# Kernel optimization log

Measured on AMD Instinct MI355X. Metric: run time of the kernel, lower is better.

The kernel has to match this reference:

```python
import math
import jax
import jax.numpy as jnp
from jax import lax

D_MODEL = 1024
BATCH = 32
SEQ = 256
DEPTH = 4
DEC_BATCH = 2
DEC_SEQ = 2048
PAST_LEN = 512

GRID_W = 64
ROPE_THETA = 10000.0
Q_BLOCK = 128
EPS = 1e-6
N_BRANCH = 4
BRANCH_W = D_MODEL // 4
FNET_GROUPS = 4
FNET_GW = BRANCH_W // FNET_GROUPS
GQA_HEADS = 4
GQA_KV_HEADS = 2
GQA_HEAD_DIM = BRANCH_W // GQA_HEADS
DIFF_HEADS = 4
DIFF_V_DIM = BRANCH_W // DIFF_HEADS
DIFF_QK_DIM = DIFF_V_DIM // 2
SGU_GROUPS = 4
SGU_CHUNK = 128
SGU_GW = BRANCH_W // SGU_GROUPS
D_FF = 4 * D_MODEL
N_MOD = 6

_IN_SPLITS = (
    BRANCH_W,
    GQA_HEADS * GQA_HEAD_DIM,
    GQA_KV_HEADS * GQA_HEAD_DIM,
    GQA_KV_HEADS * GQA_HEAD_DIM,
    DIFF_HEADS * 2 * DIFF_QK_DIM,
    DIFF_HEADS * 2 * DIFF_QK_DIM,
    DIFF_HEADS * DIFF_V_DIM,
    BRANCH_W,
    BRANCH_W,
)
IN_W = sum(_IN_SPLITS)


def _rms_norm(x, g):
    xf = x.astype(jnp.float32)
    y = xf * lax.rsqrt(jnp.mean(xf * xf, axis=-1, keepdims=True) + EPS)
    return (y * g.astype(jnp.float32)).astype(x.dtype)


def _split_cols(proj):
    idx = []
    acc = 0
    for s in _IN_SPLITS[:-1]:
        acc += s
        idx.append(acc)
    return jnp.split(proj, idx, axis=-1)


def _axial_rope(length, dim):
    rows = length // GRID_W
    row = jnp.repeat(jnp.arange(rows, dtype=jnp.float32), GRID_W)
    col = jnp.tile(jnp.arange(GRID_W, dtype=jnp.float32), rows)
    quarter = dim // 4
    inv = ROPE_THETA ** (-jnp.arange(quarter, dtype=jnp.float32) / quarter)
    ang = jnp.concatenate([row[:, None] * inv, col[:, None] * inv], axis=-1)
    return jnp.cos(ang), jnp.sin(ang)


def _apply_rope(x, cos, sin):
    half = x.shape[-1] // 2
    shape = (1, x.shape[1]) + (1,) * (x.ndim - 3) + (half,)
    c = cos.reshape(shape)
    s = sin.reshape(shape)
    xf = x.astype(jnp.float32)
    x1, x2 = xf[..., :half], xf[..., half:]
    return jnp.concatenate([x1 * c - x2 * s, x1 * s + x2 * c], axis=-1).astype(x.dtype)


def _gqa_attention(q, k, v):
    b, sq, h, dh = q.shape
    hkv = k.shape[2]
    g = h // hkv
    nb = sq // Q_BLOCK
    scale = 1.0 / math.sqrt(dh)
    qb = q.reshape(b, nb, Q_BLOCK, hkv, g, dh).transpose(1, 0, 2, 3, 4, 5)

    def one_block(qblk):
        s = jnp.einsum("bqkgd,bskd->bkgqs", qblk, k, preferred_element_type=jnp.float32) * scale
        p = jax.nn.softmax(s, axis=-1).astype(v.dtype)
        return jnp.einsum("bkgqs,bskd->bqkgd", p, v)

    o = lax.map(one_block, qb)
    return o.transpose(1, 0, 2, 3, 4, 5).reshape(b, sq, h * dh)


def _diff_attention(q, k, v, lam):
    b, sq, h, _, dq = q.shape
    nb = sq // Q_BLOCK
    scale = 1.0 / math.sqrt(dq)
    qb = q.reshape(b, nb, Q_BLOCK, h, 2, dq).transpose(1, 0, 2, 3, 4, 5)

    def one_block(qblk):
        s = jnp.einsum("bqhmd,bshmd->bhmqs", qblk, k, preferred_element_type=jnp.float32) * scale
        p = jax.nn.softmax(s, axis=-1)
        w = (p[:, :, 0] - lam * p[:, :, 1]).astype(v.dtype)
        return jnp.einsum("bhqs,bshd->bqhd", w, v)

    o = lax.map(one_block, qb)
    return o.transpose(1, 0, 2, 3, 4).reshape(b, sq, h, v.shape[-1])


def _mixer(h, lp, lam, lam_scale, ctx):
    b, length, _ = h.shape
    a, bq, bk, bv, cq, ck, cv, du, dv = _split_cols(h @ lp["w_in"])

    af = a.reshape(b, length, FNET_GROUPS, FNET_GW).astype(jnp.float32)
    af = jnp.fft.fft2(af, axes=(1, 3), norm="ortho").real
    out_a = af.astype(h.dtype).reshape(b, length, BRANCH_W) @ lp["w_fourier"]

    bq = _rms_norm(bq.reshape(b, length, GQA_HEADS, GQA_HEAD_DIM), lp["q_norm_g"])
    bk = _rms_norm(bk.reshape(b, length, GQA_KV_HEADS, GQA_HEAD_DIM), lp["k_norm_g"])
    bv = bv.reshape(b, length, GQA_KV_HEADS, GQA_HEAD_DIM)
    cq = cq.reshape(b, length, DIFF_HEADS, 2, DIFF_QK_DIM)
    ck = ck.reshape(b, length, DIFF_HEADS, 2, DIFF_QK_DIM)
    cv = cv.reshape(b, length, DIFF_HEADS, DIFF_V_DIM)

    if ctx is None:
        new_kv = (bk, bv, ck, cv)
        kb, vb, kc, vc = bk, bv, ck, cv
    else:
        new_kv = None
        cos_b, sin_b = _axial_rope(length, GQA_HEAD_DIM)
        cos_c, sin_c = _axial_rope(length, DIFF_QK_DIM)
        bq = _apply_rope(bq, cos_b, sin_b)
        bk = _apply_rope(bk, cos_b, sin_b)
        cq = _apply_rope(cq, cos_c, sin_c)
        ck = _apply_rope(ck, cos_c, sin_c)
        ctx_bk, ctx_bv, ctx_ck, ctx_cv = ctx
        kb = jnp.concatenate([ctx_bk, bk], axis=1)
        vb = jnp.concatenate([ctx_bv, bv], axis=1)
        kc = jnp.concatenate([ctx_ck, ck], axis=1)
        vc = jnp.concatenate([ctx_cv, cv], axis=1)

    out_b = _gqa_attention(bq, kb, vb)
    oc = _diff_attention(cq, kc, vc, lam)
    out_c = (_rms_norm(oc, lp["diff_norm_g"]) * lam_scale).reshape(b, length, BRANCH_W)

    du = jax.nn.gelu(du)
    dv = _rms_norm(jax.nn.gelu(dv), lp["sgu_norm_g"])
    dv = dv.reshape(b, length // SGU_CHUNK, SGU_CHUNK, SGU_GROUPS, SGU_GW)
    s = jnp.einsum("gqp,bnpgc->bnqgc", lp["w_spatial"], dv) + lp["b_spatial"].T[None, None, :, :, None]
    out_d = du * s.reshape(b, length, BRANCH_W)

    branches = jnp.stack([out_a, out_b, out_c, out_d], axis=2)
    bproj = jnp.einsum("blnc,ncd->blnd", branches, lp["w_branch"])
    gates = jax.nn.sigmoid(h @ lp["w_gate"]).reshape(b, length, N_BRANCH, D_MODEL)
    merged = jnp.sum(gates * bproj, axis=2)
    return merged @ lp["w_out"], new_kv


def _block(x, cond, lp, lam, lam_scale, ctx):
    mod = (jax.nn.silu(cond) @ lp["w_ada"] + lp["b_ada"])[:, None, :]
    sh1, sc1, g1, sh2, sc2, g2 = jnp.split(mod, N_MOD, axis=-1)
    h = _rms_norm(x, lp["norm1_g"]) * (1 + sc1) + sh1
    m, new_kv = _mixer(h, lp, lam, lam_scale, ctx)
    x = x + g1 * m
    h = _rms_norm(x, lp["norm2_g"]) * (1 + sc2) + sh2
    f = jnp.square(jax.nn.relu(h @ lp["w_mlp1"])) @ lp["w_mlp2"]
    return x + g2 * f, new_kv


def setup_inputs(seed: int = 0) -> dict:
    key = jax.random.key(seed)
    ks = jax.random.split(key, 32)
    f32 = jnp.float32

    def nrm(k, shape, scale):
        return jax.random.normal(k, shape, f32) * scale

    def gain(k, shape):
        return 1.0 + 0.01 * jax.random.normal(k, shape, f32)

    return {
        "x_prompt": nrm(ks[0], (BATCH, SEQ, D_MODEL), 1.0),
        "x_sample": nrm(ks[1], (DEC_BATCH, DEC_SEQ, D_MODEL), 1.0),
        "c": nrm(ks[2], (DEC_BATCH, D_MODEL), 1.0),
        "cache_gqa_k": nrm(ks[3], (DEC_BATCH, DEPTH, PAST_LEN, GQA_KV_HEADS, GQA_HEAD_DIM), 1.0),
        "cache_gqa_v": nrm(ks[4], (DEC_BATCH, DEPTH, PAST_LEN, GQA_KV_HEADS, GQA_HEAD_DIM), 1.0),
        "cache_diff_k": nrm(ks[5], (DEC_BATCH, DEPTH, PAST_LEN, DIFF_HEADS, 2, DIFF_QK_DIM), 1.0),
        "cache_diff_v": nrm(ks[6], (DEC_BATCH, DEPTH, PAST_LEN, DIFF_HEADS, DIFF_V_DIM), 1.0),
        "c_ctx": nrm(ks[7], (D_MODEL,), 1.0),
        "w_ada": nrm(ks[8], (DEPTH, D_MODEL, N_MOD * D_MODEL), 0.5 * D_MODEL ** -0.5),
        "b_ada": nrm(ks[9], (DEPTH, N_MOD * D_MODEL), 0.01),
        "norm1_g": gain(ks[10], (DEPTH, D_MODEL)),
        "norm2_g": gain(ks[11], (DEPTH, D_MODEL)),
        "w_in": nrm(ks[12], (DEPTH, D_MODEL, IN_W), D_MODEL ** -0.5),
        "w_fourier": nrm(ks[13], (DEPTH, BRANCH_W, BRANCH_W), BRANCH_W ** -0.5),
        "q_norm_g": gain(ks[14], (DEPTH, GQA_HEAD_DIM)),
        "k_norm_g": gain(ks[15], (DEPTH, GQA_HEAD_DIM)),
        "lambda_q1": nrm(ks[16], (DEPTH, DIFF_QK_DIM), 0.1),
        "lambda_k1": nrm(ks[17], (DEPTH, DIFF_QK_DIM), 0.1),
        "lambda_q2": nrm(ks[18], (DEPTH, DIFF_QK_DIM), 0.1),
        "lambda_k2": nrm(ks[19], (DEPTH, DIFF_QK_DIM), 0.1),
        "diff_norm_g": gain(ks[20], (DEPTH, DIFF_V_DIM)),
        "sgu_norm_g": gain(ks[21], (DEPTH, BRANCH_W)),
        "w_spatial": nrm(ks[22], (DEPTH, SGU_GROUPS, SGU_CHUNK, SGU_CHUNK), SGU_CHUNK ** -0.5),
        "b_spatial": nrm(ks[23], (DEPTH, SGU_GROUPS, SGU_CHUNK), 0.01),
        "w_gate": nrm(ks[24], (DEPTH, D_MODEL, N_BRANCH * D_MODEL), D_MODEL ** -0.5),
        "w_branch": nrm(ks[25], (DEPTH, N_BRANCH, BRANCH_W, D_MODEL), BRANCH_W ** -0.5),
        "w_out": nrm(ks[26], (DEPTH, D_MODEL, D_MODEL), D_MODEL ** -0.5),
        "w_mlp1": nrm(ks[27], (DEPTH, D_MODEL, D_FF), D_MODEL ** -0.5),
        "w_mlp2": nrm(ks[28], (DEPTH, D_FF, D_MODEL), D_FF ** -0.5),
        "final_norm_g": gain(ks[29], (D_MODEL,)),
    }


def reference(x_prompt, x_sample, c, cache_gqa_k, cache_gqa_v, cache_diff_k, cache_diff_v,
              c_ctx, w_ada, b_ada, norm1_g, norm2_g, w_in, w_fourier, q_norm_g, k_norm_g,
              lambda_q1, lambda_k1, lambda_q2, lambda_k2, diff_norm_g, sgu_norm_g,
              w_spatial, b_spatial, w_gate, w_branch, w_out, w_mlp1, w_mlp2, final_norm_g):
    xp = x_prompt
    xs = x_sample
    cond_ctx = c_ctx[None, :]
    gk, gv, dk, dv = [], [], [], []
    for l in range(DEPTH):
        lp = {
            "w_ada": w_ada[l], "b_ada": b_ada[l], "norm1_g": norm1_g[l], "norm2_g": norm2_g[l],
            "w_in": w_in[l], "w_fourier": w_fourier[l], "q_norm_g": q_norm_g[l],
            "k_norm_g": k_norm_g[l], "diff_norm_g": diff_norm_g[l], "sgu_norm_g": sgu_norm_g[l],
            "w_spatial": w_spatial[l], "b_spatial": b_spatial[l], "w_gate": w_gate[l],
            "w_branch": w_branch[l], "w_out": w_out[l], "w_mlp1": w_mlp1[l], "w_mlp2": w_mlp2[l],
        }
        lam_init = 0.8 - 0.6 * math.exp(-0.3 * l)
        lam = (jnp.exp(jnp.sum(lambda_q1[l].astype(jnp.float32) * lambda_k1[l].astype(jnp.float32)))
               - jnp.exp(jnp.sum(lambda_q2[l].astype(jnp.float32) * lambda_k2[l].astype(jnp.float32)))
               + lam_init)
        lam_scale = 1.0 - lam_init
        xp, (bk, bv, ck, cv) = _block(xp, cond_ctx, lp, lam, lam_scale, None)
        gk.append(bk)
        gv.append(bv)
        dk.append(ck)
        dv.append(cv)
        ctx = (cache_gqa_k[:, l], cache_gqa_v[:, l], cache_diff_k[:, l], cache_diff_v[:, l])
        xs, _ = _block(xs, c, lp, lam, lam_scale, ctx)
    y_prompt = _rms_norm(xp, final_norm_g)
    y_sample = _rms_norm(xs, final_norm_g)
    new_gqa_k = jnp.stack(gk, axis=1)
    new_gqa_v = jnp.stack(gv, axis=1)
    new_diff_k = jnp.stack(dk, axis=1)
    new_diff_v = jnp.stack(dv, axis=1)
    return (y_prompt, y_sample, new_gqa_k, new_gqa_v, new_diff_k, new_diff_v)
```

## Files before the change

kernel.hip:

```cpp
#include <hip/hip_runtime.h>
#include <hip/hip_cooperative_groups.h>
#include <cstdio>
#include <cstdint>
namespace cg = cooperative_groups;

#define LAS __attribute__((address_space(3)))
#define DI __device__ __forceinline__
typedef unsigned short bf16_t;
typedef short bf16x8 __attribute__((ext_vector_type(8)));
typedef short s16x4 __attribute__((ext_vector_type(4)));
typedef float f32x4 __attribute__((ext_vector_type(4)));
typedef float f32x16 __attribute__((ext_vector_type(16)));
typedef unsigned u32x4 __attribute__((ext_vector_type(4)));
typedef unsigned u32x2 __attribute__((ext_vector_type(2)));
typedef __bf16 bf16x2_t __attribute__((ext_vector_type(2)));
typedef float f32x2_t __attribute__((ext_vector_type(2)));

constexpr int T = 12288, TC = 8192, DM = 1024, NPROJ = 1792;
constexpr int NWAVES = 8;
constexpr float EPS = 1e-6f;

constexpr size_t MiB = 1u << 20;
constexpr size_t CTL_BYTES = 1 * MiB;
constexpr size_t CTL_CTR = 0;
// ... 476 lines not shown
        const int idx = (ctx ? it : it - 256) * 64 + lane;
        const int L = ctx ? 256 : 2048, c8n = ctx ? 64 : 512;
        const int j = idx / c8n, kk0 = (idx % c8n) * 8;
        const float sc = ctx ? 0.0625f : 0.022097086912079608f;
        float f[8];
#pragma unroll
        for (int e = 0; e < 8; ++e) { const int kk = kk0 + e, part = kk >= L, k = kk & (L - 1), mm = (j * k) & (L - 1);
            const float a = (float)(2 * mm) / (float)L; f[e] = (part ? -sinpif(a) : cospif(a)) * sc; }
        *(u32x4*)((bf16_t*)(ws + (ctx ? WS_FCTX : WS_FLAT)) + (size_t)j * (2 * L) + kk0) = pack8(f);
    }
    if (common && blockIdx.x == 0 && TIDX < 4) {
        const int l = TIDX; float s1 = 0.f, s2 = 0.f;
        for (int i = 0; i < 32; ++i) { s1 += p.in[16][l * 32 + i] * p.in[17][l * 32 + i]; s2 += p.in[18][l * 32 + i] * p.in[19][l * 32 + i]; }
        const float lam_init = 0.8f - 0.6f * expf(-0.3f * (float)l);
        ((float*)(ws + CTL_LAM))[l] = expf(s1) - expf(s2) + lam_init;
    }
}

DI void norm_phase(const Params& p, int l, int which) {
    const int tid_ = opaque_v(TIDX), lane = tid_ & 63, wave = __builtin_amdgcn_readfirstlane(tid_ >> 6), gw = blockIdx.x * NWAVES + wave, NGW = gridDim.x * NWAVES;
    unsigned char* ws = p.ws;
    constexpr int KR = 3;
    const float* gg = (which == 0 ? p.in[10] + l * 1024 : which == 1 ? p.in[11] + l * 1024 : p.in[29]);
    for (int row0 = gw; row0 < T; row0 += KR * NGW) {
        f32x4 v[KR][4]; float ss[KR];
#pragma unroll
        for (int k = 0; k < KR; ++k) { const int row = row0 + k * NGW < T ? row0 + k * NGW : row0;
            const float* xr = (l == 0 && which == 0) ? (row < TC ? p.in[0] + (size_t)row * 1024 : p.in[1] + (size_t)(row - TC) * 1024) : p.out + (size_t)row * 1024;
#pragma unroll
            for (int j = 0; j < 4; ++j) v[k][j] = *(const f32x4*)(xr + 4 * lane + 256 * j); }
#pragma unroll
        for (int k = 0; k < KR; ++k) { float s_ = 0.f;
#pragma unroll
            for (int j = 0; j < 4; ++j) s_ += (v[k][j].x * v[k][j].x + v[k][j].y * v[k][j].y) + (v[k][j].z * v[k][j].z + v[k][j].w * v[k][j].w);
            ss[k] = s_; }
#pragma unroll
        for (int o = 1; o < 64; o <<= 1) {
#pragma unroll
            for (int k = 0; k < KR; ++k) ss[k] += __shfl_xor(ss[k], o); }
#pragma unroll
        for (int k = 0; k < KR; ++k) {
            const int row = row0 + k * NGW;
            if (row >= T) break;
            const float rms = rsqrtf(ss[k] * (1.f / 1024.f) + EPS);
            if (which < 2) {
                const int mi = row < TC ? 0 : 1 + ((row - TC) >> 11);
                const float* md = (const float*)(ws + CTL_MOD) + (size_t)(l * 3 + mi) * 6144;
                const float* shp = md + (which == 0 ? 0 : 3072); const float* scp = md + (which == 0 ? 1024 : 4096);
                bf16_t* o = (bf16_t*)(ws + WS_H) + (size_t)row * 1024;
#pragma unroll
                for (int j = 0; j < 4; ++j) { const int c = 4 * lane + 256 * j; const f32x4 g = *(const f32x4*)(gg + c), sc = *(const f32x4*)(scp + c), sh = *(const f32x4*)(shp + c);
                    const f32x4 y = v[k][j] * rms * g * (sc + 1.f) + sh;
                    u32x2 w; w.x = cvtpk(y.x, y.y); w.y = cvtpk(y.z, y.w); *(u32x2*)(o + c) = w; }
            } else {
                float* o = p.out + (size_t)row * 1024;
#pragma unroll
                for (int j = 0; j < 4; ++j) { const int c = 4 * lane + 256 * j; const f32x4 g = *(const f32x4*)(gg + c); *(f32x4*)(o + c) = v[k][j] * rms * g; }
            }
        }
    }
}

template <int N> DI void load_bf(const bf16_t* src, float* v) {
#pragma unroll
    for (int j = 0; j < N / 8; ++j) unpack8(*(const u32x4*)(src + 8 * j), v + 8 * j);
}
template <int N> DI void load_f32(const float* src, float* v) {
#pragma unroll
    for (int j = 0; j < N / 4; ++j) { const f32x4 w = *(const f32x4*)(src + 4 * j); v[4 * j] = w[0]; v[4 * j + 1] = w[1]; v[4 * j + 2] = w[2]; v[4 * j + 3] = w[3]; }
}
template <int N> DI void store_bf(bf16_t* dst, const float* v) {
#pragma unroll
    for (int j = 0; j < N / 8; ++j) *(u32x4*)(dst + 8 * j) = pack8(v + 8 * j);
}
template <int N> DI void store_f32(float* dst, const float* v) {
#pragma unroll
    for (int j = 0; j < N / 4; ++j) *(f32x4*)(dst + 4 * j) = (f32x4){v[4 * j], v[4 * j + 1], v[4 * j + 2], v[4 * j + 3]};
}
template <int N> DI void store_tr(bf16_t* dst, size_t stride, const float* v) {
#pragma unroll
    for (int d = 0; d < N; d += 2) { const unsigned w = cvtpk(v[d], v[d + 1]); dst[(size_t)d * stride] = (bf16_t)(w & 0xffffu); dst[(size_t)(d + 1) * stride] = (bf16_t)(w >> 16); }
}
template <int N> DI void store_kfrag(bf16_t* base, int key, const float* v) {
    const int tile = key >> 5, r = key & 31;
#pragma unroll
    for (int s = 0; s < N / 16; ++s)
#pragma unroll
        for (int h = 0; h < 2; ++h) *(u32x4*)(base + ((size_t)((tile * (N / 16) + s) * 64 + h * 32 + r)) * 8) = pack8(v + 16 * s + 8 * h);
}
DI void store_vfrag(bf16_t* base, int key, const float* v) {
    const int tile = key >> 5, sp = (key >> 4) & 1, kk = key & 15, h = (kk >> 2) & 1, j = ((kk >> 3) << 2) | (kk & 3);
    bf16_t* b0 = base + ((size_t)(tile * 4 + sp) * 64 + h * 32) * 8 + j;
#pragma unroll
    for (int d = 0; d < 64; d += 2) { const unsigned w = cvtpk(v[d], v[d + 1]);
        b0[(size_t)((d >> 5) * 2 * 64 + (d & 31)) * 8] = (bf16_t)(w & 0xffffu); b0[(size_t)((d >> 5) * 2 * 64 + ((d + 1) & 31)) * 8] = (bf16_t)(w >> 16); }
}
template <int N> DI void rms_scale(float* v, const float* g) {
    float ss = 0.f;
#pragma unroll
    for (int d = 0; d < N; ++d) ss += v[d] * v[d];
    const float r = rsqrtf(ss * (1.f / N) + EPS);
#pragma unroll
    for (int d = 0; d < N; ++d) v[d] = v[d] * r * g[d];
}
template <int N> DI void rope(float* v, int pos) {
#pragma unroll
    for (int i0 = 0; i0 < N / 2; i0 += 8) {
        const int pk = opaque_v(pos);
        const float frow = (float)(pk >> 6), fcol = (float)(pk & 63);
#pragma unroll
        for (int i = i0; i < i0 + 8; ++i) {
            const int q = i % (N / 4);
            const float inv = exp2f(-(float)q * (13.287712379549449f / (float)(N / 4)));
            const float ang = (i < N / 4 ? frow : fcol) * inv;
            const float c = __cosf(ang), s = __sinf(ang);
            const float x1 = v[i], x2 = v[i + N / 2];
            v[i] = x1 * c - x2 * s; v[i + N / 2] = x1 * s + x2 * c;
        }
    }
}

DI void pp_phase(const Params& p, int l) {
    const int tid_ = opaque_v(TIDX), lane = tid_ & 63, wave = __builtin_amdgcn_readfirstlane(tid_ >> 6), gw = blockIdx.x * NWAVES + wave, NGW = gridDim.x * NWAVES;
    unsigned char* ws = p.ws;
    const bf16_t* proj = (const bf16_t*)(ws + WS_PROJ);
    unsigned char* att = ws + WS_ATT;
    constexpr int NT_ITEMS = 192 * 29, NC_ITEMS = 16 * 16;
    for (int it = gw; it < NT_ITEMS + NC_ITEMS; it += NGW) {
        if (it < NT_ITEMS) {
            const int tile = it / 29, task = it % 29, t = tile * 64 + lane;
            const bool ctx = t < TC;
            const int b = ctx ? (t >> 8) : ((t - TC) >> 11), s = ctx ? (t & 255) : ((t - TC) & 2047);
            const bf16_t* prow = proj + (size_t)t * NPROJ;
            if (task < 4) {
                float v[64]; load_bf<64>(prow + task * 64, v);
                rms_scale<64>(v, p.in[14] + l * 64);
                if (!ctx) rope<64>(v, s);
                store_bf<64>((bf16_t*)(att + A_QB) + (size_t)t * 256 + task * 64, v);
            } else if (task < 6) {
                const int hk = task - 4;
                float v[64]; load_bf<64>(prow + 256 + hk * 64, v);
                rms_scale<64>(v, p.in[15] + l * 64);
                if (ctx) { store_f32<64>(p.out + O_GK + ((size_t)((b * 4 + l) * 256 + s) * 2 + hk) * 64, v);
                           store_kfrag<64>((bf16_t*)(att + A_KBC) + (size_t)(b * 2 + hk) * 256 * 64, s, v); }
                else { rope<64>(v, s); store_kfrag<64>((bf16_t*)(att + A_KBL) + (size_t)(b * 2 + hk) * 2560 * 64, 512 + s, v); }
            } else if (task < 8) {
                const int hk = task - 6;
                float v[64]; load_bf<64>(prow + 384 + hk * 64, v);
                if (ctx) { store_f32<64>(p.out + O_GV + ((size_t)((b * 4 + l) * 256 + s) * 2 + hk) * 64, v);
                           store_vfrag((bf16_t*)(att + A_VBC) + (size_t)(b * 2 + hk) * 64 * 256, s, v); }
                else store_vfrag((bf16_t*)(att + A_VBL) + (size_t)(b * 2 + hk) * 64 * 2560, 512 + s, v);
            } else if (task < 16) {
                const int hm = task - 8;
                (void)hm;
            } else if (task < 24) {
                const int hm = task - 16;
                float v[32]; load_bf<32>(prow + 768 + hm * 32, v);
                if (ctx) { store_f32<32>(p.out + O_DK + ((size_t)((b * 4 + l) * 256 + s) * 8 + hm) * 32, v);
                           store_kfrag<32>((bf16_t*)(att + A_KCC) + (size_t)(b * 8 + hm) * 256 * 32, s, v); }
                else { rope<32>(v, s); store_kfrag<32>((bf16_t*)(att + A_KCL) + (size_t)(b * 8 + hm) * 2560 * 32, 512 + s, v); }
            } else if (task < 28) {
                const int h = task - 24;
                float v[64]; load_bf<64>(prow + 1024 + h * 64, v);
                if (ctx) { store_f32<64>(p.out + O_DV + ((size_t)((b * 4 + l) * 256 + s) * 4 + h) * 64, v);
                           store_vfrag((bf16_t*)(att + A_VCC) + (size_t)(b * 4 + h) * 64 * 256, s, v); }
                else store_vfrag((bf16_t*)(att + A_VCL) + (size_t)(b * 4 + h) * 64 * 2560, 512 + s, v);
            } else {
                float ss = 0.f;
#pragma unroll 1
                for (int jb = 0; jb < 32; jb += 8) {
                    u32x4 rw[8];
#pragma unroll
                    for (int j = 0; j < 8; ++j) rw[j] = *(const u32x4*)(prow + 1536 + 8 * (jb + j));
#pragma unroll
                    for (int j = 0; j < 8; ++j) { float v[8]; unpack8(rw[j], v);
#pragma unroll
                        for (int e = 0; e < 8; ++e) ss += v[e] * v[e]; }
                }
                const float r = rsqrtf(ss * (1.f / 256.f) + EPS);
                const int chunk = t >> 7, pp = t & 127;
                const float* sg = p.in[21] + l * 256;
                bf16_t* dvt = (bf16_t*)(ws + WS_DVT);
#pragma unroll 1
                for (int jb = 0; jb < 32; jb += 8) {
                    u32x4 rw[8];
#pragma unroll
                    for (int j = 0; j < 8; ++j) rw[j] = *(const u32x4*)(prow + 1536 + 8 * (jb + j));
                    const int g = jb >> 3;
                    bf16_t* d0 = dvt + ((size_t)((g >> 1) * 6144 + chunk * 64) * 256 + (g & 1) * 128 + pp);
#pragma unroll
                    for (int j = 0; j < 8; ++j) { float v[8]; unpack8(rw[j], v);
                        const f32x4 s0 = *(const f32x4*)(sg + 8 * (jb + j)), s1 = *(const f32x4*)(sg + 8 * (jb + j) + 4);
                        const float sv[8] = {s0.x, s0.y, s0.z, s0.w, s1.x, s1.y, s1.z, s1.w};
#pragma unroll
                        for (int e = 0; e < 8; e += 2) { const int c = 8 * j + e;
                            const unsigned w = cvtpk(v[e] * r * sv[e], v[e + 1] * r * sv[e + 1]);
                            d0[(size_t)c * 256] = (bf16_t)(w & 0xffffu); d0[(size_t)(c + 1) * 256] = (bf16_t)(w >> 16); } }
                }
            }
        } else {
            const int ci = it - NT_ITEMS, tile = ci / 16, task = ci % 16, ct = tile * 64 + lane, b = ct >> 9, pos = ct & 511;
            const size_t crow = (size_t)(b * 4 + l) * 512 + pos;
            if (task < 2) { float v[64]; load_f32<64>(p.in[3] + (crow * 2 + task) * 64, v); store_kfrag<64>((bf16_t*)(att + A_KBL) + (size_t)(b * 2 + task) * 2560 * 64, pos, v); }
            else if (task < 4) { const int hk = task - 2; float v[64]; load_f32<64>(p.in[4] + (crow * 2 + hk) * 64, v); store_vfrag((bf16_t*)(att + A_VBL) + (size_t)(b * 2 + hk) * 64 * 2560, pos, v); }
            else if (task < 12) { const int hm = task - 4; float v[32]; load_f32<32>(p.in[5] + (crow * 8 + hm) * 32, v); store_kfrag<32>((bf16_t*)(att + A_KCL) + (size_t)(b * 8 + hm) * 2560 * 32, pos, v); }
            else { const int h = task - 12; float v[64]; load_f32<64>(p.in[6] + (crow * 4 + h) * 64, v); store_vfrag((bf16_t*)(att + A_VCL) + (size_t)(b * 4 + h) * 64 * 2560, pos, v); }
        }
    }
}

#define MFMA32(a, b, c) __builtin_amdgcn_mfma_f32_32x32x16_bf16((a), (b), (c), 0, 0, 0)
template <int DQK, int NMAP>
DI void attn_core(const bf16_t* Q, int ldq, const bf16_t* K, size_t kmapstride, const bf16_t* VT, int kb, int ke, float cs, f32x16 (&o)[NMAP][2], float (&mrun)[NMAP], float (&lrun)[NMAP], int lane) {
    constexpr int NS = DQK / 16;
    const int r = lane & 31, h = lane >> 5;
    bf16x8 qf[NMAP][NS];
#pragma unroll
    for (int mp = 0; mp < NMAP; ++mp)
#pragma unroll
        for (int s = 0; s < NS; ++s) qf[mp][s] = *(const bf16x8*)(Q + (size_t)r * ldq + mp * 32 + 16 * s + 8 * h);
#pragma unroll
    for (int mp = 0; mp < NMAP; ++mp) { mrun[mp] = -1e30f; lrun[mp] = 0.f;
#pragma unroll
        for (int i = 0; i < 16; ++i) { o[mp][0][i] = 0.f; o[mp][1][i] = 0.f; } }
    const unsigned lo16 = (unsigned)lane * 16u;
    bf16x8 Ka[NMAP][NS], Kb[NMAP][NS], Va[2][2], Vb[2][2];
    f32x16 Sx, Sy;
    bf16x8 P0a, P0b, P1a, P1b;
#define AT_LOADK(Kx, tile) do { _Pragma("unroll") for (int mp_ = 0; mp_ < NMAP; ++mp_) _Pragma("unroll") for (int s_ = 0; s_ < NS; ++s_) \
        Kx[mp_][s_] = *(const bf16x8*)((const char*)K + ((size_t)mp_ * kmapstride + (size_t)((tile) * NS + s_) * 512) * 2 + lo16); } while (0)
#define AT_LOADV(Vx, tile) do { _Pragma("unroll") for (int mt_ = 0; mt_ < 2; ++mt_) _Pragma("unroll") for (int sp_ = 0; sp_ < 2; ++sp_) \
        Vx[mt_][sp_] = *(const bf16x8*)((const char*)VT + (size_t)(((tile) * 2 + mt_) * 2 + sp_) * 1024 + lo16); } while (0)
#define AT_QK(Sd, Kx, mp) do { _Pragma("unroll") for (int i_ = 0; i_ < 16; ++i_) Sd[i_] = 0.f; _Pragma("unroll") for (int s_ = 0; s_ < NS; ++s_) Sd = MFMA32(Kx[mp][s_], qf[mp][s_], Sd); } while (0)
#define AT_PV(Pa_, Pb_, Vx, mp) do { _Pragma("unroll") for (int mt_ = 0; mt_ < 2; ++mt_) { o[mp][mt_] = MFMA32(Vx[mt_][0], Pa_, o[mp][mt_]); o[mp][mt_] = MFMA32(Vx[mt_][1], Pb_, o[mp][mt_]); } } while (0)
#define AT_SOFTMAX(S, mp, Pa_, Pb_) do { \
        float mx = fmaxf(fmaxf(S[0], S[1]), fmaxf(S[2], S[3])); \
        _Pragma("unroll") for (int i = 4; i < 16; i += 4) mx = fmaxf(mx, fmaxf(fmaxf(S[i], S[i + 1]), fmaxf(S[i + 2], S[i + 3]))); \
        { const auto sw_ = __builtin_amdgcn_permlane32_swap(__builtin_bit_cast(unsigned, mx), __builtin_bit_cast(unsigned, mx), false, false); \
          mx = fmaxf(__builtin_bit_cast(float, sw_[0]), __builtin_bit_cast(float, sw_[1])); } \
        if (__builtin_amdgcn_ballot_w64(mx > mrun[mp]) != 0ull) { \
            const float mn = fmaxf(mrun[mp], mx); \
            const float alpha = __builtin_amdgcn_exp2f((mrun[mp] - mn) * cs); \
            mrun[mp] = mn; lrun[mp] *= alpha; \
            o[mp][0] *= alpha; o[mp][1] *= alpha; \
        } \
        const float nb = mrun[mp] * cs; \
        float ps = 0.f; \
        { float pv[8]; _Pragma("unroll") for (int i = 0; i < 8; ++i) { pv[i] = __builtin_amdgcn_exp2f(S[i] * cs - nb); ps += pv[i]; } Pa_ = __builtin_bit_cast(bf16x8, pack8(pv)); } \
        { float pv[8]; _Pragma("unroll") for (int i = 0; i < 8; ++i) { pv[i] = __builtin_amdgcn_exp2f(S[8 + i] * cs - nb); ps += pv[i]; } Pb_ = __builtin_bit_cast(bf16x8, pack8(pv)); } \
        lrun[mp] += ps; \
    } while (0)
    const int t0 = kb >> 5, t1 = ke >> 5, tl = t1 - 1;
#define AT_CL(t) ((t) < tl ? (t) : tl)
    AT_LOADK(Ka, t0); AT_LOADV(Va, t0); AT_LOADK(Kb, t0 + 1); AT_LOADV(Vb, t0);
    AT_QK(Sx, Ka, 0);
    { const bf16x8 z = {0, 0, 0, 0, 0, 0, 0, 0}; P0a = z; P0b = z; P1a = z; P1b = z; }
    if constexpr (NMAP == 1) {
        AT_LOADK(Ka, AT_CL(t0 + 2));
        for (int t = t0; t < t1; t += 2) {
            AT_QK(Sy, Kb, 0); AT_LOADK(Kb, AT_CL(t + 3));
            AT_PV(P1a, P1b, Vb, 0); AT_LOADV(Vb, t + 1);
            AT_SOFTMAX(Sx, 0, P0a, P0b);
            AT_QK(Sx, Ka, 0); AT_LOADK(Ka, AT_CL(t + 4));
            AT_PV(P0a, P0b, Va, 0); AT_LOADV(Va, AT_CL(t + 2));
            AT_SOFTMAX(Sy, 0, P1a, P1b);
        }
        AT_PV(P1a, P1b, Vb, 0);
    } else {
        for (int t = t0; t < t1; t += 2) {
            AT_QK(Sy, Ka, 1); AT_LOADK(Ka, AT_CL(t + 2));
            AT_PV(P0a, P0b, Va, 0); AT_PV(P1a, P1b, Va, 1); AT_LOADV(Va, t);
            AT_SOFTMAX(Sx, 0, P0a, P0b);
            AT_QK(Sx, Kb, 0);
            AT_SOFTMAX(Sy, 1, P1a, P1b);
            AT_QK(Sy, Kb, 1); AT_LOADK(Kb, AT_CL(t + 3));
            AT_PV(P0a, P0b, Va, 0); AT_PV(P1a, P1b, Va, 1); AT_LOADV(Va, t + 1);
            AT_SOFTMAX(Sx, 0, P0a, P0b);
            AT_QK(Sx, Ka, 0);
            AT_SOFTMAX(Sy, 1, P1a, P1b);
        }
        AT_PV(P0a, P0b, Va, 0); AT_PV(P1a, P1b, Va, 1);
    }
#undef AT_LOADK
#undef AT_LOADV
#undef AT_QK
#undef AT_PV
#undef AT_SOFTMAX
#undef AT_CL
}

template <int DQK, int NMAP>
DI void attn_core_staged(const bf16_t* Q, int ldq, int rope_pos0, const bf16_t* K, size_t kmapstride, const bf16_t* VT, int half, int ntile, float cs, f32x16 (&o)[NMAP][2], float (&mrun)[NMAP], float (&lrun)[NMAP],
                         int lane, int wave, LAS unsigned char* ring) {
    constexpr int NS = DQK / 16;
    const int r = lane & 31, h = lane >> 5;
    bf16x8 qf[NMAP][NS];
#pragma unroll
    for (int mp = 0; mp < NMAP; ++mp)
#pragma unroll
        for (int s = 0; s < NS; ++s) qf[mp][s] = *(const bf16x8*)(Q + (size_t)r * ldq + mp * 32 + 16 * s + 8 * h);
    if (NMAP == 2 && rope_pos0 >= 0) {
        const int pos = (rope_pos0 + r) & 2047;
        const float fa = (float)(h ? (pos & 63) : (pos >> 6));
#pragma unroll
        for (int mp = 0; mp < NMAP; ++mp) {
            float x1[8], x2[8];
            unpack8(__builtin_bit_cast(u32x4, qf[mp][0]), x1); unpack8(__builtin_bit_cast(u32x4, qf[mp][1]), x2);
#pragma unroll
            for (int jj = 0; jj < 8; ++jj) {
                const float inv = exp2f(-(float)jj * (13.287712379549449f / 8.f));
                const float ang = fa * inv, c = __cosf(ang), sn = __sinf(ang);
                const float a = x1[jj], b = x2[jj];
                x1[jj] = a * c - b * sn; x2[jj] = a * sn + b * c;
            }
            qf[mp][0] = __builtin_bit_cast(bf16x8, pack8(x1)); qf[mp][1] = __builtin_bit_cast(bf16x8, pack8(x2));
        }
    }
#pragma unroll
    for (int mp = 0; mp < NMAP; ++mp) { mrun[mp] = -1e30f; lrun[mp] = 0.f;
#pragma unroll
        for (int i = 0; i < 16; ++i) { o[mp][0][i] = 0.f; o[mp][1][i] = 0.f; } }
    const char* src[2]; size_t tstride[2];
#pragma unroll
    for (int j = 0; j < 2; ++j) { const int pc = 2 * wave + j, hh = pc >> 3, q = pc & 7;
        if (q < 4) { const int mp = NMAP == 1 ? 0 : (q >> 1), sx = NMAP == 1 ? q : (q & 1);
            src[j] = (const char*)K + ((size_t)mp * kmapstride + (size_t)((hh * ntile) * NS + sx) * 512) * 2 + lane * 16; tstride[j] = (size_t)NS * 1024; }
        else { src[j] = (const char*)VT + (size_t)(((hh * ntile) * 2 + ((q - 4) >> 1)) * 2 + ((q - 4) & 1)) * 1024 + lane * 16; tstride[j] = 4096; } }
#define AS_ISSUE(t) do { _Pragma("unroll") for (int j_ = 0; j_ < 2; ++j_) \
        __builtin_amdgcn_global_load_lds((const unsigned*)(src[j_] + (size_t)(t) * tstride[j_]), (LAS unsigned*)(ring + ((t) & 3) * 16384 + (2 * wave + j_) * 1024), 16, 0, 0); } while (0)
    asm volatile("s_waitcnt vmcnt(0)" ::: "memory");
    AS_ISSUE(0); AS_ISSUE(1); AS_ISSUE(2);
    for (int t = 0; t < ntile; ++t) {
        asm volatile("s_waitcnt vmcnt(4)" ::: "memory");
        __builtin_amdgcn_s_barrier();
        AS_ISSUE(t + 3);
        const LAS unsigned char* sl = ring + (t & 3) * 16384 + half * 8192 + lane * 16;
        bf16x8 kf[NMAP][NS], vf[2][2];
#pragma unroll
        for (int mp = 0; mp < NMAP; ++mp)
#pragma unroll
            for (int s = 0; s < NS; ++s) kf[mp][s] = *(const LAS bf16x8*)(sl + (mp * NS + s) * 1024);
#pragma unroll
        for (int mt = 0; mt < 2; ++mt)
#pragma unroll
            for (int sp = 0; sp < 2; ++sp) vf[mt][sp] = *(const LAS bf16x8*)(sl + 4096 + (mt * 2 + sp) * 1024);
#pragma unroll
        for (int mp = 0; mp < NMAP; ++mp) {
            f32x16 S;
#pragma unroll
            for (int i = 0; i < 16; ++i) S[i] = 0.f;
#pragma unroll
            for (int s = 0; s < NS; ++s) S = MFMA32(kf[mp][s], qf[mp][s], S);
            float mx = fmaxf(fmaxf(S[0], S[1]), fmaxf(S[2], S[3]));
#pragma unroll
            for (int i = 4; i < 16; i += 4) mx = fmaxf(mx, fmaxf(fmaxf(S[i], S[i + 1]), fmaxf(S[i + 2], S[i + 3])));
            { const auto sw_ = __builtin_amdgcn_permlane32_swap(__builtin_bit_cast(unsigned, mx), __builtin_bit_cast(unsigned, mx), false, false);
              mx = fmaxf(__builtin_bit_cast(float, sw_[0]), __builtin_bit_cast(float, sw_[1])); }
            if (__builtin_amdgcn_ballot_w64(mx > mrun[mp]) != 0ull) {
                const float mn = fmaxf(mrun[mp], mx);
                const float alpha = __builtin_amdgcn_exp2f((mrun[mp] - mn) * cs);
                mrun[mp] = mn; lrun[mp] *= alpha;
                o[mp][0] *= alpha; o[mp][1] *= alpha;
            }
            const float nb = mrun[mp] * cs;
            float ps = 0.f; bf16x8 pa, pb;
            { float pv[8];
#pragma unroll
              for (int i = 0; i < 8; ++i) { pv[i] = __builtin_amdgcn_exp2f(S[i] * cs - nb); ps += pv[i]; } pa = __builtin_bit_cast(bf16x8, pack8(pv)); }
            { float pv[8];
#pragma unroll
              for (int i = 0; i < 8; ++i) { pv[i] = __builtin_amdgcn_exp2f(S[8 + i] * cs - nb); ps += pv[i]; } pb = __builtin_bit_cast(bf16x8, pack8(pv)); }
            lrun[mp] += ps;
#pragma unroll
            for (int mt = 0; mt < 2; ++mt) { o[mp][mt] = MFMA32(vf[mt][0], pa, o[mp][mt]); o[mp][mt] = MFMA32(vf[mt][1], pb, o[mp][mt]); }
        }
    }
    asm volatile("s_waitcnt vmcnt(0)" ::: "memory");
    __builtin_amdgcn_s_barrier();
#undef AS_ISSUE
}

template <int TYPE>
DI void attn_item(const Params& p, int l, int lat, int b, int head, int qt, int part, int nparts, LAS float* xch, bool combine, int lane, int wave, LAS unsigned char* lds) {
    constexpr int NMAP = TYPE == 0 ? 1 : 2;
    constexpr int DQK = TYPE == 0 ? 64 : 32;
    unsigned char* ws = p.ws;
    unsigned char* att = ws + WS_ATT;
    bf16_t* br = (bf16_t*)(ws + WS_BR);
    const int r = lane & 31, h = lane >> 5;
    const int token0 = (lat ? TC + b * 2048 : b * 256) + qt * 32;
    const int nkeys = lat ? 2560 : 256;
    const int kb = part * (nkeys / nparts), ke = kb + nkeys / nparts;
    const bf16_t *Q, *K, *VT; size_t kms = 0; float cs; int ldq = 256, rope0 = -1;
    if (TYPE == 0) {
        const int hk = head >> 1;
        Q = (const bf16_t*)(att + A_QB) + (size_t)token0 * 256 + head * 64;
        K = lat ? (const bf16_t*)(att + A_KBL) + (size_t)(b * 2 + hk) * 2560 * 64 : (const bf16_t*)(att + A_KBC) + (size_t)(b * 2 + hk) * 256 * 64;
        VT = lat ? (const bf16_t*)(att + A_VBL) + (size_t)(b * 2 + hk) * 64 * 2560 : (const bf16_t*)(att + A_VBC) + (size_t)(b * 2 + hk) * 64 * 256;
        cs = 0.125f * 1.4426950408889634f;
    } else {
        Q = (const bf16_t*)(ws + WS_PROJ) + (size_t)token0 * NPROJ + 512 + head * 64; ldq = NPROJ;
        if (lat) rope0 = (token0 - TC) & 2047;
        K = lat ? (const bf16_t*)(att + A_KCL) + (size_t)(b * 8 + head * 2) * 2560 * 32 : (const bf16_t*)(att + A_KCC) + (size_t)(b * 8 + head * 2) * 256 * 32;
        VT = lat ? (const bf16_t*)(att + A_VCL) + (size_t)(b * 4 + head) * 64 * 2560 : (const bf16_t*)(att + A_VCC) + (size_t)(b * 4 + head) * 64 * 256;
        kms = (size_t)nkeys * 32; cs = 0.17677669529663687f * 1.4426950408889634f;
    }
    f32x16 o[NMAP][2]; float mr[NMAP], lr[NMAP];
    if (combine) attn_core_staged<DQK, NMAP>(Q, ldq, rope0, K, kms, VT, part, nkeys / (32 * nparts), cs, o, mr, lr, lane, wave, lds);
    else attn_core<DQK, NMAP>(Q, ldq, K, kms, VT, kb, ke, cs, o, mr, lr, lane);
    if (combine) {
        if (part == 1) {
#pragma unroll
            for (int mp = 0; mp < NMAP; ++mp) {
#pragma unroll
                for (int mt = 0; mt < 2; ++mt)
#pragma unroll
                    for (int i = 0; i < 16; ++i) xch[((mp * 2 + mt) * 16 + i) * 64 + lane] = o[mp][mt][i];
                xch[(64 + mp * 2) * 64 + lane] = mr[mp]; xch[(65 + mp * 2) * 64 + lane] = lr[mp];
            }
        }
        __syncthreads();
        if (part == 1) return;
#pragma unroll
        for (int mp = 0; mp < NMAP; ++mp) {
            const float m2 = xch[(64 + mp * 2) * 64 + lane], l2 = xch[(65 + mp * 2) * 64 + lane];
            const float mn = fmaxf(mr[mp], m2), a1 = __builtin_amdgcn_exp2f((mr[mp] - mn) * cs), a2 = __builtin_amdgcn_exp2f((m2 - mn) * cs);
            lr[mp] = lr[mp] * a1 + l2 * a2;
#pragma unroll
            for (int mt = 0; mt < 2; ++mt)
#pragma unroll
                for (int i = 0; i < 16; ++i) o[mp][mt][i] = o[mp][mt][i] * a1 + xch[((mp * 2 + mt) * 16 + i) * 64 + lane] * a2;
        }
    }
    float ls[NMAP];
#pragma unroll
    for (int mp = 0; mp < NMAP; ++mp) ls[mp] = lr[mp] + __shfl_xor(lr[mp], 32);
    if (TYPE == 0) {
        const float inv = 1.f / ls[0];
        bf16_t* dst = br + (size_t)(token0 + r) * 1280 + 512 + head * 64;
#pragma unroll
        for (int mt = 0; mt < 2; ++mt)
#pragma unroll
            for (int g4 = 0; g4 < 4; ++g4) { u32x2 w; w.x = cvtpk(o[0][mt][4 * g4] * inv, o[0][mt][4 * g4 + 1] * inv); w.y = cvtpk(o[0][mt][4 * g4 + 2] * inv, o[0][mt][4 * g4 + 3] * inv);
                *(u32x2*)(dst + 32 * mt + 8 * g4 + 4 * h) = w; }
    } else {
        const float lam = ((const float*)(ws + CTL_LAM))[l];
        const float lam_scale = 1.f - (0.8f - 0.6f * expf(-0.3f * (float)l));
        const float i0 = 1.f / ls[0], i1 = lam / ls[NMAP - 1];
        float ss = 0.f;
#pragma unroll
        for (int mt = 0; mt < 2; ++mt)
#pragma unroll
            for (int i = 0; i < 16; ++i) { const float v = o[0][mt][i] * i0 - o[NMAP - 1][mt][i] * i1; o[0][mt][i] = v; ss += v * v; }
        ss += __shfl_xor(ss, 32);
        const float rn = rsqrtf(ss * (1.f / 64.f) + EPS) * lam_scale;
        const float* dg = p.in[20] + l * 64;
        bf16_t* dst = br + (size_t)(token0 + r) * 1280 + 768 + head * 64;
#pragma unroll
        for (int mt = 0; mt < 2; ++mt)
#pragma unroll
            for (int g4 = 0; g4 < 4; ++g4) { const int d0 = 32 * mt + 8 * g4 + 4 * h; const f32x4 g = *(const f32x4*)(dg + d0);
                u32x2 w; w.x = cvtpk(o[0][mt][4 * g4] * rn * g[0], o[0][mt][4 * g4 + 1] * rn * g[1]); w.y = cvtpk(o[0][mt][4 * g4 + 2] * rn * g[2], o[0][mt][4 * g4 + 3] * rn * g[3]);
                *(u32x2*)(dst + d0) = w; }
    }
}

DI void attn_phase(const Params& p, int l, LAS unsigned char* lds) {
    const int tid_ = opaque_v(TIDX), lane = tid_ & 63, wave = __builtin_amdgcn_readfirstlane(tid_ >> 6);
    const int bx = blockIdx.x;
    const int bb = bx - 32;
    LAS float* xch = (LAS float*)lds + (wave & 3) * (68 * 64);
    { int n0 = -1, nstep = 0, ncnt = 0;
      if (bx < 32) { n0 = bx * 8 + wave; nstep = 256; ncnt = 2; }
      else if (bb >= 160) { n0 = 512 + (bb - 160) * 8 + wave; nstep = 512; ncnt = 3; }
      if (bx < 32) {
        for (int j = 0; j < ncnt; ++j) { const int n = n0 + j * nstep, i2 = (n & 1) ? 1024 + (n >> 1) : (n >> 1);
            const int type = i2 >> 10, rem = i2 & 1023, b = rem >> 5, head = (rem >> 3) & 3, qt = rem & 7;
            if (type == 0) attn_item<0>(p, l, 0, b, head, qt, 0, 1, xch, false, lane, wave, lds);
            else attn_item<1>(p, l, 0, b, head, qt, 0, 1, xch, false, lane, wave, lds); }
        return;
      }
    }
    for (int round = 0; round < 2; ++round) {
        if (round == 1 && (bb < 128 || bb >= 160)) break;
        const int q = bb * 4 + (wave & 3);
        int type, ii;
        if (round == 0) { type = q < 512 ? 1 : 0; ii = q < 512 ? q : q - 512; }
        else { type = 0; ii = 384 + (bb - 128) * 4 + (wave & 3); }
        const int b = ii >> 8, head = (ii >> 6) & 3, qt = ii & 63;
        if (type == 0) attn_item<0>(p, l, 1, b, head, qt, wave >> 2, 2, xch, true, lane, wave, lds);
        else attn_item<1>(p, l, 1, b, head, qt, wave >> 2, 2, xch, true, lane, wave, lds);
        __syncthreads();
    }
    if (bb >= 160)
    for (int j = 0; j < 3; ++j) { const int n = 512 + (bb - 160) * 8 + wave + j * 512, i2 = (n & 1) ? 1024 + (n >> 1) : (n >> 1);
        const int type = i2 >> 10, rem = i2 & 1023, b = rem >> 5, head = (rem >> 3) & 3, qt = rem & 7;
        if (type == 0) attn_item<0>(p, l, 0, b, head, qt, 0, 1, xch, false, lane, wave, lds);
        else attn_item<1>(p, l, 0, b, head, qt, 0, 1, xch, false, lane, wave, lds);
    }
}

#define XB_TMO      128
#define XB_XCNT(j)  (256  + 64 * (j))
#define XB_XSUB(j)  (1280 + 64 * (j))
#define XB_XGEN(j)  (2304 + 64 * (j))
#define XB_TOP      3328
#define XB_TOPGEN   3392
#define XCD_BAR_WORDS 3456
#define XB_SPIN_CAP (1u << 20)
DI unsigned xb_ld(unsigned* p)              { return __hip_atomic_load(p, __ATOMIC_RELAXED, __HIP_MEMORY_SCOPE_AGENT); }
DI unsigned xb_add(unsigned* p, unsigned v) { return __hip_atomic_fetch_add(p, v, __ATOMIC_RELAXED, __HIP_MEMORY_SCOPE_AGENT); }
DI unsigned xb_xcc_id() { return (unsigned)__builtin_amdgcn_s_getreg((3 << 11) | 20) & 0xFu; }
#define XB_SPIN(cond, bar) do { unsigned _sp = 0; while (cond) { __builtin_amdgcn_s_sleep(1); \
    if ((++_sp & 255u) == 0u) { if (xb_ld(&(bar)[XB_TMO])) break; if (_sp > XB_SPIN_CAP) { atomicAdd(&(bar)[XB_TMO], 1u); break; } } } } while (0)
struct XcdBarrier { unsigned* bar; unsigned x; volatile LAS unsigned* st; };
DI XcdBarrier xcd_barrier_post(unsigned* bar, volatile LAS unsigned* st) {
    XcdBarrier b; b.bar = bar; b.x = xb_xcc_id(); b.st = st;
    if (TIDX == 0) (void)xb_add(&bar[XB_XCNT(b.x)], 1u);
    return b;
}
DI void xcd_barrier_complete(unsigned* bar, unsigned x, unsigned& nloc, unsigned& nx) {
    const unsigned G = gridDim.x * gridDim.y * gridDim.z;
    unsigned sum, cnt, mine, sp = 0u;
    for (;;) {
        sum = 0u; cnt = 0u; mine = 0u;
#pragma unroll
        for (unsigned j = 0; j < 16; ++j) { const unsigned c = xb_ld(&bar[XB_XCNT(j)]); sum += c; cnt += (c > 0u) ? 1u : 0u; mine = (j == x) ? c : mine; }
        if (sum == G) break;
        __builtin_amdgcn_s_sleep(1);
        if ((++sp & 255u) == 0u) { if (xb_ld(&bar[XB_TMO])) break; if (sp > XB_SPIN_CAP) { atomicAdd(&bar[XB_TMO], 1u); break; } }
    }
    nloc = mine > 0u ? mine : 1u; nx = cnt > 0u ? cnt : 1u;
}
DI void xcd_barrier(const XcdBarrier& b) {
    asm volatile("s_waitcnt vmcnt(0)" ::: "memory");
    __syncthreads();
    if (TIDX == 0) {
        unsigned* bar = b.bar;
        __builtin_amdgcn_s_waitcnt(0);
        unsigned nloc = b.st[0], nx = b.st[1];
        if (nloc == 0u) { xcd_barrier_complete(bar, b.x, nloc, nx); b.st[0] = nloc; b.st[1] = nx; }
        const unsigned old = xb_add(&bar[XB_XSUB(b.x)], 1u);
        const unsigned gen = old / nloc;
        if (old + 1u == (gen + 1u) * nloc) {
            __builtin_amdgcn_fence(__ATOMIC_RELEASE, "agent");
            asm volatile("s_waitcnt vmcnt(0)" ::: "memory");
            const unsigned og = xb_add(&bar[XB_TOP], 1u);
            const unsigned tg = og / nx;
            if (og + 1u == (tg + 1u) * nx) xb_add(&bar[XB_TOPGEN], 1u);
            else XB_SPIN(xb_ld(&bar[XB_TOPGEN]) == tg, bar);
            __builtin_amdgcn_fence(__ATOMIC_ACQUIRE, "agent");
            xb_add(&bar[XB_XGEN(b.x)], 1u);
            asm volatile("s_waitcnt vmcnt(0)" ::: "memory");
        } else {
            XB_SPIN(xb_ld(&bar[XB_XGEN(b.x)]) == gen, bar);
            __builtin_amdgcn_fence(__ATOMIC_ACQUIRE, "agent");
            asm volatile("s_waitcnt vmcnt(0)" ::: "memory");
        }
    }
    __syncthreads();
}

__global__ void __launch_bounds__(NWAVES * 64, 2) mega_fwd(Params p) {
    extern __shared__ __attribute__((aligned(16))) unsigned char lds_raw[];
    LAS unsigned char* lds = (LAS unsigned char*)lds_raw;
    cg::grid_group grid = cg::this_grid();
    const int G = gridDim.x, bx = blockIdx.x;
    unsigned char* ws = p.ws;

    { const unsigned hw_ = (unsigned)__builtin_amdgcn_s_getreg((5 << 11) | 4) & 63u; ((volatile LAS int*)(131072 + 64))[hw_] = (int)(__builtin_amdgcn_workitem_id_x() >> 6); }
    __syncthreads();
    volatile LAS unsigned* bst = (volatile LAS unsigned*)(lds + 131072);
    if (TIDX == 0) { bst[0] = 0u; bst[1] = 0u; }
    if (bx == 0 && TIDX < 64) for (int i = TIDX; i < 8192; i += 64) ((unsigned*)(ws + CTL_BAR))[i] = 0u;
    asm volatile("s_waitcnt vmcnt(0)" ::: "memory");
    grid.sync();
    (void)xcd_barrier_post((unsigned*)(ws + CTL_BAR), bst);
#define XBAR() do { XcdBarrier xb_; xb_.bar = (unsigned*)(p.ws + CTL_BAR); xb_.x = xb_xcc_id(); xb_.st = (volatile LAS unsigned*)(lds + 131072); xcd_barrier(xb_); } while (0)
    prologue(p, lds, 0, 4, bx, G, true);
    XBAR();
    for (int st = 0; st < 36; ++st) {
        const int l = st / 9, k = st % 9;
        if (k == 0 || k == 6) norm_phase(p, l, k == 0 ? 0 : 1);
        else if (k == 2) pp_phase(p, l);
        else {
            const int j0 = k == 1 ? J_G1A : k == 3 ? J_DFTL : k == 4 ? J_G2 : k == 5 ? J_G3 : k == 7 ? J_G4 : J_G5;
            const int j1 = k == 1 ? J_G1B : k == 3 ? J_SGU : j0;
            unsigned char* wl = ws + WS_W + (size_t)l * W_LAYER;
            for (int job = j0; job <= j1; ++job) {
                Sched S; S.job = job; S.G = G; S.c = bx; S.nM = 48; S.nN = 4; S.nt = 16; S.lda = 1024; S.ldb = 1024;
                switch (job) {
                case J_G1A: S.A = (const char*)(ws + WS_H); S.B = (const char*)(wl + W_CAT); S.nN = 23; break;
                case J_G1B: S.A = (const char*)(wl + W_A); S.B = (const char*)(ws + WS_H); S.nM = 2; S.nN = 48; S.c = (bx - 80 + G) % G; break;
                case J_DFTL: S.A = (const char*)(ws + WS_FLAT); S.B = (const char*)(ws + WS_ZTL); S.lda = 4096; S.ldb = 4096; S.nM = 16; S.nN = 2; break;
                case J_DFTC: S.A = (const char*)(ws + WS_FCTX); S.B = (const char*)(ws + WS_ZTC); S.lda = 512; S.ldb = 512; S.nM = 32; S.nN = 2; S.c = (bx - 32 + G) % G; break;
                case J_SGU: S.A = (const char*)(wl + W_SP); S.B = (const char*)(ws + WS_DVT); S.lda = 256; S.ldb = 256; S.nM = 2; S.nN = 24; S.c = (bx - 96 + G) % G; break;
                case J_G2: S.A = (const char*)(ws + WS_BR); S.B = (const char*)(wl + W_BALL); S.lda = 1280; S.ldb = 1280; break;
                case J_G3: S.A = (const char*)(ws + WS_MERGED); S.B = (const char*)(wl + W_OUT); break;
                case J_G4: S.A = (const char*)(ws + WS_H); S.B = (const char*)(wl + W_1); S.nN = 16; break;
                default: S.A = (const char*)(ws + WS_GATES); S.B = (const char*)(wl + W_2); S.lda = 4096; S.ldb = 4096; S.nt = 64; break;
                }
                S.nwg = S.nM * S.nN;
                const Epi E{job, l, p};
                pg8::gemm_phase<Epi, Sched>(lds, S.lda, S.ldb, S, E);
            }
            if (k == 3) attn_phase(p, l, lds);
        }
        XBAR();
    }
    norm_phase(p, 0, 2);
}

extern "C" void kernel_launch(void* const* d_in, const int* in_sizes, int n_in, void* d_out, int out_size, void* d_ws, size_t ws_size, hipStream_t stream) {
    static int grid = 0;
    constexpr int LDS_BYTES = 131072 + 1024;
    if (grid == 0) {
        if (n_in != 30 || ws_size < WS_END) { fprintf(stderr, "kernel_launch: n_in %d ws %zu (need %zu)\n", n_in, ws_size, (size_t)WS_END); grid = -1; return; }
        int dev = 0, cus = 0, per_cu = 0;
        (void)hipGetDevice(&dev);
        (void)hipDeviceGetAttribute(&cus, hipDeviceAttributeMultiprocessorCount, dev);
        (void)hipFuncSetAttribute((const void*)mega_fwd, hipFuncAttributeMaxDynamicSharedMemorySize, LDS_BYTES);
        (void)hipOccupancyMaxActiveBlocksPerMultiprocessor(&per_cu, (const void*)mega_fwd, NWAVES * 64, LDS_BYTES);
        if (per_cu < 1) per_cu = 1;
        grid = cus;
        (void)hipGetLastError();
    }
    if (grid < 0) return;
    Params prm{};
    for (int i = 0; i < 30; ++i) prm.in[i] = (const float*)d_in[i];
    prm.out = (float*)d_out; prm.ws = (unsigned char*)d_ws;
    void* args[] = {&prm};
    hipError_t e = hipLaunchCooperativeKernel((const void*)mega_fwd, dim3(grid), dim3(NWAVES * 64), args, LDS_BYTES, stream);
    if (e != hipSuccess) fprintf(stderr, "cooperative launch failed: %s (grid %d)\n", hipGetErrorString(e), grid);
}
```

Before: 2.875 ms.

## Precompute rotary on differential-attention latent queries in projection epilogue

```diff
diff --git a/kernel.hip b/kernel.hip
--- a/kernel.hip
+++ b/kernel.hip
@@ -652,7 +652,11 @@
                 else store_vfrag((bf16_t*)(att + A_VBL) + (size_t)(b * 2 + hk) * 64 * 2560, 512 + s, v);
             } else if (task < 16) {
                 const int hm = task - 8;
-                (void)hm;
+                if (!ctx) {
+                    float v[32]; load_bf<32>(prow + 512 + hm * 32, v);
+                    rope<32>(v, s);
+                    store_bf<32>((bf16_t*)(att + A_QC) + (size_t)t * 256 + hm * 32, v);
+                }
             } else if (task < 24) {
                 const int hm = task - 16;
                 float v[32]; load_bf<32>(prow + 768 + hm * 32, v);
@@ -790,7 +794,7 @@
 }
 
 template <int DQK, int NMAP>
-DI void attn_core_staged(const bf16_t* Q, int ldq, int rope_pos0, const bf16_t* K, size_t kmapstride, const bf16_t* VT, int half, int ntile, float cs, f32x16 (&o)[NMAP][2], float (&mrun)[NMAP], float (&lrun)[NMAP],
+DI void attn_core_staged(const bf16_t* Q, const bf16_t* K, size_t kmapstride, const bf16_t* VT, int half, int ntile, float cs, f32x16 (&o)[NMAP][2], float (&mrun)[NMAP], float (&lrun)[NMAP],
                          int lane, int wave, LAS unsigned char* ring) {
     constexpr int NS = DQK / 16;
     const int r = lane & 31, h = lane >> 5;
@@ -798,24 +802,7 @@
 #pragma unroll
     for (int mp = 0; mp < NMAP; ++mp)
 #pragma unroll
-        for (int s = 0; s < NS; ++s) qf[mp][s] = *(const bf16x8*)(Q + (size_t)r * ldq + mp * 32 + 16 * s + 8 * h);
-    if (NMAP == 2 && rope_pos0 >= 0) {
-        const int pos = (rope_pos0 + r) & 2047;
-        const float fa = (float)(h ? (pos & 63) : (pos >> 6));
-#pragma unroll
-        for (int mp = 0; mp < NMAP; ++mp) {
-            float x1[8], x2[8];
-            unpack8(__builtin_bit_cast(u32x4, qf[mp][0]), x1); unpack8(__builtin_bit_cast(u32x4, qf[mp][1]), x2);
-#pragma unroll
-            for (int jj = 0; jj < 8; ++jj) {
-                const float inv = exp2f(-(float)jj * (13.287712379549449f / 8.f));
-                const float ang = fa * inv, c = __cosf(ang), sn = __sinf(ang);
-                const float a = x1[jj], b = x2[jj];
-                x1[jj] = a * c - b * sn; x2[jj] = a * sn + b * c;
-            }
-            qf[mp][0] = __builtin_bit_cast(bf16x8, pack8(x1)); qf[mp][1] = __builtin_bit_cast(bf16x8, pack8(x2));
-        }
-    }
+        for (int s = 0; s < NS; ++s) qf[mp][s] = *(const bf16x8*)(Q + (size_t)r * 256 + mp * 32 + 16 * s + 8 * h);
 #pragma unroll
     for (int mp = 0; mp < NMAP; ++mp) { mrun[mp] = -1e30f; lrun[mp] = 0.f;
 #pragma unroll
@@ -891,7 +878,7 @@
     const int token0 = (lat ? TC + b * 2048 : b * 256) + qt * 32;
     const int nkeys = lat ? 2560 : 256;
     const int kb = part * (nkeys / nparts), ke = kb + nkeys / nparts;
-    const bf16_t *Q, *K, *VT; size_t kms = 0; float cs; int ldq = 256, rope0 = -1;
+    const bf16_t *Q, *K, *VT; size_t kms = 0; float cs; int ldq = 256;
     if (TYPE == 0) {
         const int hk = head >> 1;
         Q = (const bf16_t*)(att + A_QB) + (size_t)token0 * 256 + head * 64;
@@ -899,14 +886,14 @@
         VT = lat ? (const bf16_t*)(att + A_VBL) + (size_t)(b * 2 + hk) * 64 * 2560 : (const bf16_t*)(att + A_VBC) + (size_t)(b * 2 + hk) * 64 * 256;
         cs = 0.125f * 1.4426950408889634f;
     } else {
-        Q = (const bf16_t*)(ws + WS_PROJ) + (size_t)token0 * NPROJ + 512 + head * 64; ldq = NPROJ;
-        if (lat) rope0 = (token0 - TC) & 2047;
+        if (lat) Q = (const bf16_t*)(att + A_QC) + (size_t)token0 * 256 + head * 64;
+        else { Q = (const bf16_t*)(ws + WS_PROJ) + (size_t)token0 * NPROJ + 512 + head * 64; ldq = NPROJ; }
         K = lat ? (const bf16_t*)(att + A_KCL) + (size_t)(b * 8 + head * 2) * 2560 * 32 : (const bf16_t*)(att + A_KCC) + (size_t)(b * 8 + head * 2) * 256 * 32;
         VT = lat ? (const bf16_t*)(att + A_VCL) + (size_t)(b * 4 + head) * 64 * 2560 : (const bf16_t*)(att + A_VCC) + (size_t)(b * 4 + head) * 64 * 256;
         kms = (size_t)nkeys * 32; cs = 0.17677669529663687f * 1.4426950408889634f;
     }
     f32x16 o[NMAP][2]; float mr[NMAP], lr[NMAP];
-    if (combine) attn_core_staged<DQK, NMAP>(Q, ldq, rope0, K, kms, VT, part, nkeys / (32 * nparts), cs, o, mr, lr, lane, wave, lds);
+    if (combine) attn_core_staged<DQK, NMAP>(Q, K, kms, VT, part, nkeys / (32 * nparts), cs, o, mr, lr, lane, wave, lds);
     else attn_core<DQK, NMAP>(Q, ldq, K, kms, VT, kb, ke, cs, o, mr, lr, lane);
     if (combine) {
         if (part == 1) {
@@ -974,7 +961,7 @@
       if (bx < 32) { n0 = bx * 8 + wave; nstep = 256; ncnt = 2; }
       else if (bb >= 160) { n0 = 512 + (bb - 160) * 8 + wave; nstep = 512; ncnt = 3; }
       if (bx < 32) {
-        for (int j = 0; j < ncnt; ++j) { const int n = n0 + j * nstep, i2 = (n & 1) ? 1024 + (n >> 1) : (n >> 1);
+        for (int j = 0; j < ncnt; ++j) { const int n = n0 + j * nstep, i2 = n;
             const int type = i2 >> 10, rem = i2 & 1023, b = rem >> 5, head = (rem >> 3) & 3, qt = rem & 7;
             if (type == 0) attn_item<0>(p, l, 0, b, head, qt, 0, 1, xch, false, lane, wave, lds);
             else attn_item<1>(p, l, 0, b, head, qt, 0, 1, xch, false, lane, wave, lds); }
@@ -993,7 +980,7 @@
         __syncthreads();
     }
     if (bb >= 160)
-    for (int j = 0; j < 3; ++j) { const int n = 512 + (bb - 160) * 8 + wave + j * 512, i2 = (n & 1) ? 1024 + (n >> 1) : (n >> 1);
+    for (int j = 0; j < 3; ++j) { const int n = 512 + (bb - 160) * 8 + wave + j * 512, i2 = n;
         const int type = i2 >> 10, rem = i2 & 1023, b = rem >> 5, head = (rem >> 3) & 3, qt = rem & 7;
         if (type == 0) attn_item<0>(p, l, 0, b, head, qt, 0, 1, xch, false, lane, wave, lds);
         else attn_item<1>(p, l, 0, b, head, qt, 0, 1, xch, false, lane, wave, lds);
```

Measured after the change: 2.845 ms. About the same (-1.1%).
